# Optimization experiments

Measured on AMD Instinct MI355X. Metric: run time of the kernel, lower is better.

## Reference

```python
import jax
import jax.numpy as jnp
from jax import lax

D_MODEL = 4096
BATCH = 2
SEQ = 8192
DEPTH = 2

MEM_LEN = 256
N_MIXERS = 2
N_POOL_LAYERS = (DEPTH + N_MIXERS - 1) // N_MIXERS
N_NSA_LAYERS = DEPTH // N_MIXERS

POOL_WINDOWS = (2, 4, 8, 16)
POOL_GROUPS = len(POOL_WINDOWS)
POOL_GC = D_MODEL // POOL_GROUPS

HEAD_DIM = 128
NSA_HEADS = D_MODEL // HEAD_DIM
NSA_KV_GROUPS = 4
NSA_HPG = NSA_HEADS // NSA_KV_GROUPS
NSA_BRANCHES = 3
CMP_LEN = 32
CMP_STRIDE = 16
CMP_HIDDEN = 512
SEL_BLOCK = 64
N_SELECT = 16
WINDOW = 512
NSA_Q_BLOCK = 64
Q_WIDTH = NSA_HEADS * HEAD_DIM
KV_WIDTH = NSA_BRANCHES * 2 * NSA_KV_GROUPS * HEAD_DIM
GATE_WIDTH = NSA_BRANCHES * NSA_HEADS
NSA_IN_WIDTH = Q_WIDTH + KV_WIDTH + GATE_WIDTH
FORCED_SCORE = 1e6

XA_HEADS = 4
XA_WIDTH = XA_HEADS * HEAD_DIM

D_FF = 11008
CONV_WIDTH = 3

RMS_EPS = 1e-6
NEG_BIG = -1e30


def rmsnorm(x, g):
    xf = x.astype(jnp.float32)
    y = xf * lax.rsqrt(jnp.mean(xf * xf, axis=-1, keepdims=True) + RMS_EPS)
    return (y * g.astype(jnp.float32)).astype(x.dtype)


def alibi_slopes(n):
    return 2.0 ** (-8.0 * jnp.arange(1, n + 1, dtype=jnp.float32) / n)


def masked_softmax(s, mask):
    s = jnp.where(mask, s, NEG_BIG)
    m = jnp.max(s, axis=-1, keepdims=True)
    e = jnp.exp(s - m) * mask
    return e / jnp.maximum(jnp.sum(e, axis=-1, keepdims=True), 1e-30)


def pool_mixer(h, w, scale):
    B, S, D = h.shape
    hf = h.astype(jnp.float32)
    csum = jnp.cumsum(hf, axis=1)
    t1 = jnp.arange(1, S + 1, dtype=jnp.float32)
    parts = []
    for g, win in enumerate(POOL_WINDOWS):
        c = csum[..., g * POOL_GC:(g + 1) * POOL_GC]
        c_prev = jnp.pad(c, ((0, 0), (win, 0), (0, 0)))[:, :S]
        cnt = jnp.minimum(t1, float(win))
        parts.append((c - c_prev) / cnt[None, :, None])
    pooled = jnp.concatenate(parts, axis=-1)
    d = (pooled - hf).astype(h.dtype).reshape(B, S, POOL_GROUPS, POOL_GC)
    y = jnp.einsum('bsgc,gcd->bsgd', d, w).reshape(B, S, D)
    return y * scale


def compress_blocks(raw, pos, w1, b1, w2):
    B, S, G, dh = raw.shape
    ratio = CMP_LEN // CMP_STRIDE
    nch = S // CMP_STRIDE
    nc = nch - ratio + 1
    chunks = raw.reshape(B, nch, CMP_STRIDE, G, dh)
    blocks = jnp.concatenate([chunks[:, r:r + nc] for r in range(ratio)], axis=2)
    blocks = blocks + pos[None, None, :, None, :]
    flat = blocks.transpose(0, 1, 3, 2, 4).reshape(B, nc, G, CMP_LEN * dh)
    hid = jax.nn.gelu(flat @ w1 + b1)
    return hid @ w2


def nsa_mixer(h, w_in, w_out, cmp_pos, cmp_w1, cmp_b1, cmp_w2):
    B, S, _ = h.shape
    G, J, dh = NSA_KV_GROUPS, NSA_HPG, HEAD_DIM
    proj = h @ w_in
    q = proj[..., :Q_WIDTH].reshape(B, S, G, J, dh)
    kv = proj[..., Q_WIDTH:Q_WIDTH + KV_WIDTH].reshape(B, S, NSA_BRANCHES, 2, G, dh)
    gates = jax.nn.sigmoid(proj[..., Q_WIDTH + KV_WIDTH:].astype(jnp.float32)).reshape(B, S, NSA_BRANCHES, G, J)

    k_cmp = compress_blocks(kv[:, :, 0, 0], cmp_pos[0], cmp_w1[0], cmp_b1[0], cmp_w2[0])
    v_cmp = compress_blocks(kv[:, :, 0, 1], cmp_pos[1], cmp_w1[1], cmp_b1[1], cmp_w2[1])
    nc = k_cmp.shape[1]
    ns = S // SEL_BLOCK
    n_top = min(N_SELECT, ns)
    k_sel = kv[:, :, 1, 0].reshape(B, ns, SEL_BLOCK, G, dh).transpose(0, 3, 1, 2, 4)
    v_sel = kv[:, :, 1, 1].reshape(B, ns, SEL_BLOCK, G, dh).transpose(0, 3, 1, 2, 4)
    k_win = jnp.pad(kv[:, :, 2, 0], ((0, 0), (WINDOW, 0), (0, 0), (0, 0)))
    v_win = jnp.pad(kv[:, :, 2, 1], ((0, 0), (WINDOW, 0), (0, 0), (0, 0)))

    slope_b = alibi_slopes(NSA_HEADS).reshape(G, J)[None, :, :, None, None]
    scale = HEAD_DIM ** -0.5
    cmp_start = jnp.arange(nc) * CMP_STRIDE
    cmp_end = (cmp_start + CMP_LEN - 1).astype(jnp.float32)
    sel_start = jnp.arange(ns) * SEL_BLOCK
    overlap = ((cmp_start[:, None] < sel_start[None, :] + SEL_BLOCK)
               & (cmp_start[:, None] + CMP_LEN > sel_start[None, :])).astype(jnp.float32)
    blk_ids = jnp.arange(ns)
    bi = jnp.arange(B)[:, None, None, None]
    gi = jnp.arange(G)[None, :, None, None]
    sel_off = jnp.arange(SEL_BLOCK)
    win_off = jnp.arange(WINDOW + NSA_Q_BLOCK)
    QB = NSA_Q_BLOCK

    def block(qb):
        start = qb * QB
        t = start + jnp.arange(QB)
        tf = t.astype(jnp.float32)
        q_blk = lax.dynamic_slice_in_dim(q, start, QB, axis=1)
        g_blk = lax.dynamic_slice_in_dim(gates, start, QB, axis=1)
        d_c = tf[:, None] - cmp_end[None, :]
        s_c = jnp.einsum('bqgjd,bcgd->bgjqc', q_blk, k_cmp).astype(jnp.float32) * scale - slope_b * d_c
        p_c = masked_softmax(s_c, d_c >= 0)
        o_c = jnp.einsum('bgjqc,bcgd->bqgjd', p_c.astype(v_cmp.dtype), v_cmp)
        score = jnp.einsum('bgqc,cn->bgqn', jnp.sum(p_c, axis=2), overlap)
        cur = t // SEL_BLOCK
        forced = (blk_ids[None, :] == 0) | (blk_ids[None, :] == cur[:, None]) | (blk_ids[None, :] == cur[:, None] - 1)
        future = blk_ids[None, :] > cur[:, None]
        score = jnp.where(future, -1.0, jnp.where(forced, FORCED_SCORE, score))
        _, idx = lax.top_k(score, n_top)
        kg = k_sel[bi, gi, idx].reshape(B, G, QB, n_top * SEL_BLOCK, dh)
        vg = v_sel[bi, gi, idx].reshape(B, G, QB, n_top * SEL_BLOCK, dh)
        pos = (idx[..., None] * SEL_BLOCK + sel_off).reshape(B, G, QB, n_top * SEL_BLOCK)
        d_s = (t[None, None, :, None] - pos).astype(jnp.float32)[:, :, None]
        s_s = jnp.einsum('bqgjd,bgqkd->bgjqk', q_blk, kg).astype(jnp.float32) * scale - slope_b * d_s
        p_s = masked_softmax(s_s, d_s >= 0)
        o_s = jnp.einsum('bgjqk,bgqkd->bqgjd', p_s.astype(vg.dtype), vg)
        kw = lax.dynamic_slice_in_dim(k_win, start, WINDOW + QB, axis=1)
        vw = lax.dynamic_slice_in_dim(v_win, start, WINDOW + QB, axis=1)
        pos_w = start - WINDOW + win_off
        d_w = t[:, None] - pos_w[None, :]
        mask_w = (d_w >= 0) & (d_w < WINDOW) & (pos_w[None, :] >= 0)
        s_w = jnp.einsum('bqgjd,bkgd->bgjqk', q_blk, kw).astype(jnp.float32) * scale - slope_b * d_w.astype(jnp.float32)
        p_w = masked_softmax(s_w, mask_w)
        o_w = jnp.einsum('bgjqk,bkgd->bqgjd', p_w.astype(vw.dtype), vw)
        g = g_blk[..., None]
        o = g[:, :, 0] * o_c + g[:, :, 1] * o_s + g[:, :, 2] * o_w
        return o.astype(h.dtype)

    o = lax.map(block, jnp.arange(S // QB))
    o = o.transpose(1, 0, 2, 3, 4, 5).reshape(B, S, Q_WIDTH)
    return o @ w_out


def mem_cross_attn(h, memn, wq, wkv, wo):
    B, S, _ = h.shape
    M = memn.shape[1]
    q = (h @ wq).reshape(B, S, XA_HEADS, HEAD_DIM)
    kv = (memn @ wkv).reshape(B, M, 2, XA_HEADS, HEAD_DIM)
    k, v = kv[:, :, 0], kv[:, :, 1]
    s = jnp.einsum('bshd,bmhd->bhsm', q, k).astype(jnp.float32) * (HEAD_DIM ** -0.5)
    p = jax.nn.softmax(s, axis=-1)
    o = jnp.einsum('bhsm,bmhd->bshd', p.astype(v.dtype), v).reshape(B, S, XA_WIDTH)
    return o @ wo


def conv_ffn(h, w_gu, conv_w, conv_b, w_down):
    gu = h @ w_gu
    gate, up = gu[..., :D_FF], gu[..., D_FF:]
    gp = jnp.pad(gate, ((0, 0), (CONV_WIDTH - 1, 0), (0, 0)))
    gate = conv_w[0] * gp[:, :-2] + conv_w[1] * gp[:, 1:-1] + conv_w[2] * gp[:, 2:] + conv_b
    return (jax.nn.silu(gate) * up) @ w_down


def setup_inputs(seed: int = 0) -> dict:
    key = jax.random.key(seed)
    ks = jax.random.split(key, 24)
    f32 = jnp.float32

    def nrm(k, shape, s):
        return jax.random.normal(k, shape, f32) * s

    return {
        "x": nrm(ks[0], (BATCH, SEQ, D_MODEL), 1.0),
        "mem": nrm(ks[1], (BATCH, MEM_LEN, D_MODEL), 1.0),
        "ln_mix": 1.0 + nrm(ks[2], (DEPTH, 2, D_MODEL), 0.05),
        "ln_xa": 1.0 + nrm(ks[3], (DEPTH, 2, D_MODEL), 0.05),
        "ln_ffn": 1.0 + nrm(ks[4], (DEPTH, 2, D_MODEL), 0.05),
        "mem_norm": 1.0 + nrm(ks[5], (D_MODEL,), 0.05),
        "pool_w": nrm(ks[6], (N_POOL_LAYERS, POOL_GROUPS, POOL_GC, POOL_GC), POOL_GC ** -0.5),
        "pool_scale": 1.0 + nrm(ks[7], (N_POOL_LAYERS, D_MODEL), 0.1),
        "nsa_w_in": nrm(ks[8], (N_NSA_LAYERS, D_MODEL, NSA_IN_WIDTH), D_MODEL ** -0.5),
        "nsa_w_out": nrm(ks[9], (N_NSA_LAYERS, Q_WIDTH, D_MODEL), Q_WIDTH ** -0.5),
        "nsa_cmp_pos": nrm(ks[10], (N_NSA_LAYERS, 2, CMP_LEN, HEAD_DIM), 0.5),
        "nsa_cmp_w1": nrm(ks[11], (N_NSA_LAYERS, 2, CMP_LEN * HEAD_DIM, CMP_HIDDEN), (CMP_LEN * HEAD_DIM) ** -0.5),
        "nsa_cmp_b1": nrm(ks[12], (N_NSA_LAYERS, 2, CMP_HIDDEN), 0.01),
        "nsa_cmp_w2": nrm(ks[13], (N_NSA_LAYERS, 2, CMP_HIDDEN, HEAD_DIM), CMP_HIDDEN ** -0.5),
        "xa_wq": nrm(ks[14], (DEPTH, D_MODEL, XA_WIDTH), D_MODEL ** -0.5),
        "xa_wkv": nrm(ks[15], (DEPTH, D_MODEL, 2 * XA_WIDTH), D_MODEL ** -0.5),
        "xa_wo": nrm(ks[16], (DEPTH, XA_WIDTH, D_MODEL), XA_WIDTH ** -0.5),
        "ffn_w_gu": nrm(ks[17], (DEPTH, D_MODEL, 2 * D_FF), D_MODEL ** -0.5),
        "ffn_conv_w": nrm(ks[18], (DEPTH, CONV_WIDTH, D_FF), CONV_WIDTH ** -0.5),
        "ffn_conv_b": nrm(ks[19], (DEPTH, D_FF), 0.01),
        "ffn_w_down": nrm(ks[20], (DEPTH, D_FF, D_MODEL), D_FF ** -0.5),
    }


def reference(x, mem, ln_mix, ln_xa, ln_ffn, mem_norm, pool_w, pool_scale, nsa_w_in, nsa_w_out,
              nsa_cmp_pos, nsa_cmp_w1, nsa_cmp_b1, nsa_cmp_w2, xa_wq, xa_wkv, xa_wo,
              ffn_w_gu, ffn_conv_w, ffn_conv_b, ffn_w_down):
    memn = rmsnorm(mem, mem_norm)
    h = x
    for i in range(DEPTH):
        j = i // N_MIXERS
        a = rmsnorm(h, ln_mix[i, 0])
        if i % N_MIXERS == 0:
            a = pool_mixer(a, pool_w[j], pool_scale[j])
        else:
            a = nsa_mixer(a, nsa_w_in[j], nsa_w_out[j], nsa_cmp_pos[j], nsa_cmp_w1[j],
                          nsa_cmp_b1[j], nsa_cmp_w2[j])
        h = h + rmsnorm(a, ln_mix[i, 1])
        c = mem_cross_attn(rmsnorm(h, ln_xa[i, 0]), memn, xa_wq[i], xa_wkv[i], xa_wo[i])
        h = h + rmsnorm(c, ln_xa[i, 1])
        f = conv_ffn(rmsnorm(h, ln_ffn[i, 0]), ffn_w_gu[i], ffn_conv_w[i], ffn_conv_b[i], ffn_w_down[i])
        h = h + rmsnorm(f, ln_ffn[i, 1])
    return h
```

## Files before the change

kernel.hip:

```cpp
#include <hip/hip_runtime.h>
#include <cstdio>
#include <cstdint>

#ifndef MK_N_LAUNCHES
#define MK_N_LAUNCHES 1
#endif

#define GAS __attribute__((address_space(1)))
#define LAS __attribute__((address_space(3)))
typedef unsigned short bf16_t;
typedef short bf16x8 __attribute__((ext_vector_type(8)));
typedef short s16x4 __attribute__((ext_vector_type(4)));
typedef float f32x4 __attribute__((ext_vector_type(4)));
typedef float f32x2 __attribute__((ext_vector_type(2)));
typedef float f32x16 __attribute__((ext_vector_type(16)));
typedef unsigned u32x4 __attribute__((ext_vector_type(4)));
typedef unsigned u32x2 __attribute__((ext_vector_type(2)));

constexpr int NWAVES = 8, NTHR = 512;
constexpr int BATCH = 2, SEQ = 8192, DM = 4096, MTOK = BATCH * SEQ;
constexpr int MEMLEN = 256, MMEM = BATCH * MEMLEN;
constexpr int PGC = 1024;
constexpr int HD = 128, NSA_G = 4, NSA_J = 8;
constexpr int QW = 4096, KVW = 3072, GW_ = 96, NSA_INW = QW + KVW + GW_;
constexpr int NSA_INP = 7424;
constexpr int CMP_HID = 512, NCMP = 511, NSEL = 128;
constexpr int XAW = 512;
constexpr int DFF = 11008, DFF2 = 22016;
constexpr float RMS_EPS = 1e-6f;
constexpr float LOG2E = 1.4426950408889634f;
constexpr float QK_C2 = 1.4426950408889634f * 0.08838834764831845f;

constexpr size_t MiB = 1u << 20;
constexpr size_t WS_CTL = 0, CTL_ZERO_BYTES = 1 * MiB;
constexpr size_t WS_POOLW = 1 * MiB;
constexpr size_t WS_NSAIN = 9 * MiB;
constexpr size_t WS_NSAOUT = 67 * MiB;
constexpr size_t WS_CMPW1 = 99 * MiB;
constexpr size_t WS_CMPW2 = 107 * MiB;
constexpr size_t WS_XAQ = 108 * MiB;
constexpr size_t WS_XAKV = 116 * MiB;
constexpr size_t WS_XAO = 132 * MiB;
constexpr size_t WS_WGU = 140 * MiB;
constexpr size_t WS_WDN = 484 * MiB;
constexpr size_t WS_HN = 656 * MiB;
constexpr size_t WS_Y = 784 * MiB;
constexpr size_t WS_SSP = 912 * MiB;
constexpr size_t WS_XR = 916 * MiB;
constexpr size_t WS_CMPB = 916 * MiB + 512 * 1024;
constexpr size_t WS_MEMN = 917 * MiB;
constexpr size_t WS_KVMEM = 921 * MiB;
constexpr size_t WS_QX = 923 * MiB;
constexpr size_t WS_OX = 939 * MiB;
constexpr size_t WS_GU = 955 * MiB;
constexpr size_t WS_ACT = 1643 * MiB;
constexpr size_t WS_NQ = 1987 * MiB;
constexpr size_t WS_NKV = 2115 * MiB;
constexpr size_t WS_GATES = 2212 * MiB;
constexpr size_t WS_HID = 2218 * MiB;
constexpr size_t WS_KVC = 2226 * MiB;
constexpr size_t WS_NO = 2228 * MiB;
constexpr size_t WS_STASH = 2356 * MiB;
constexpr size_t WS_END = 2420 * MiB;
constexpr int CW_BAR = 4096;

constexpr int RING_BYTES = 131072;
constexpr int LDSCTL_OFF = RING_BYTES, MISC_OFF = LDSCTL_OFF + 320;
constexpr int LDS_BYTES = 147456;

#define LDS_WAIT() asm volatile("s_waitcnt lgkmcnt(0)" ::: "memory")
#define VM_WAIT() asm volatile("s_waitcnt vmcnt(0)" ::: "memory")
__device__ __forceinline__ unsigned cvtpk(float lo, float hi) { unsigned r; asm volatile("v_cvt_pk_bf16_f32 %0, %1, %2" : "=v"(r) : "v"(lo), "v"(hi)); return r; }
__device__ __forceinline__ float bflo(unsigned w) { return __uint_as_float(w << 16); }
__device__ __forceinline__ float bfhi(unsigned w) { return __uint_as_float(w & 0xffff0000u); }
__device__ __forceinline__ int otid() { int t; asm volatile("v_mov_b32 %0, %1" : "=v"(t) : "v"((int)threadIdx.x)); return t; }
__device__ __forceinline__ float wave_sum(float v) {
#pragma unroll
    for (int o = 1; o < 64; o <<= 1) v += __shfl_xor(v, o);
    return v;
}
#define DPPF(v, ctrl) __int_as_float(__builtin_amdgcn_update_dpp(__float_as_int(v), __float_as_int(v), (ctrl), 0xF, 0xF, false))
__device__ __forceinline__ float wave_max(float v) {
    v = fmaxf(v, DPPF(v, 0xB1)); v = fmaxf(v, DPPF(v, 0x4E)); v = fmaxf(v, DPPF(v, 0x141)); v = fmaxf(v, DPPF(v, 0x140));
    v = fmaxf(v, DPPF(v, 0x142)); v = fmaxf(v, DPPF(v, 0x143));
    return __int_as_float(__builtin_amdgcn_readlane(__float_as_int(v), 63));
}
__device__ __forceinline__ float sigmoidf_(float x) { return __builtin_amdgcn_rcpf(1.0f + __builtin_amdgcn_exp2f(-x * LOG2E)); }
__device__ __forceinline__ float gelu_tanh(float x) { const float u = 0.7978845608028654f * (x + 0.044715f * x * x * x); return x * __builtin_amdgcn_rcpf(1.0f + __builtin_amdgcn_exp2f(-2.0f * LOG2E * u)); }

#define XB_TMO      128
#define XB_XCNT(j)  (256  + 64 * (j))
#define XB_XSUB(j)  (1280 + 64 * (j))
#define XB_XGEN(j)  (2304 + 64 * (j))
#define XB_TOP      3328
#define XB_TOPGEN   3392
#define XCD_BAR_WORDS 3456
#define XB_SPIN_CAP (1u << 18)
__device__ __forceinline__ unsigned xb_ld(unsigned* p)              { return __hip_atomic_load(p, __ATOMIC_RELAXED, __HIP_MEMORY_SCOPE_AGENT); }
__device__ __forceinline__ unsigned xb_add(unsigned* p, unsigned v) { return __hip_atomic_fetch_add(p, v, __ATOMIC_RELAXED, __HIP_MEMORY_SCOPE_AGENT); }
__device__ __forceinline__ unsigned xb_xcc_id() { return (unsigned)__builtin_amdgcn_s_getreg((3 << 11) | 20) & 0xFu; }
#define XB_SPIN(cond, bar) do { unsigned _sp = 0; while (cond) { __builtin_amdgcn_s_sleep(1); \
    if ((++_sp & 255u) == 0u) { if (xb_ld(&(bar)[XB_TMO])) break; if (_sp > XB_SPIN_CAP) { atomicAdd(&(bar)[XB_TMO], 1u); break; } } } } while (0)
struct XcdBarrier { unsigned* bar; unsigned x; volatile LAS unsigned* st; };
__device__ __forceinline__ XcdBarrier xcd_barrier_post(unsigned* bar, volatile LAS unsigned* st) {
    XcdBarrier b; b.bar = bar; b.x = xb_xcc_id(); b.st = st;
    if (threadIdx.x == 0) (void)xb_add(&bar[XB_XCNT(b.x)], 1u);
    return b;
}
__device__ __forceinline__ void xcd_barrier_complete(unsigned* bar, unsigned x, unsigned& nloc, unsigned& nx) {
    const unsigned G = gridDim.x * gridDim.y * gridDim.z;
    unsigned sum, cnt, mine, sp = 0u;
    for (;;) {
        sum = 0u; cnt = 0u; mine = 0u;
#pragma unroll
        for (unsigned j = 0; j < 16; ++j) { const unsigned c = xb_ld(&bar[XB_XCNT(j)]); sum += c; cnt += (c > 0u) ? 1u : 0u; mine = (j == x) ? c : mine; }
        if (sum == G) break;
        __builtin_amdgcn_s_sleep(1);
        if ((++sp & 255u) == 0u) { if (xb_ld(&bar[XB_TMO])) break; if (sp > XB_SPIN_CAP) { atomicAdd(&bar[XB_TMO], 1u); break; } }
    }
    nloc = mine > 0u ? mine : 1u; nx = cnt > 0u ? cnt : 1u;
}
__device__ __forceinline__ void xcd_barrier(const XcdBarrier& b) {
    asm volatile("s_waitcnt vmcnt(0)" ::: "memory");
    __syncthreads();
    if (threadIdx.x == 0) {
        unsigned* bar = b.bar;
        __builtin_amdgcn_s_waitcnt(0);
        unsigned nloc = b.st[0], nx = b.st[1];
        if (nloc == 0u) { xcd_barrier_complete(bar, b.x, nloc, nx); b.st[0] = nloc; b.st[1] = nx; }
        const unsigned old = xb_add(&bar[XB_XSUB(b.x)], 1u);
        const unsigned gen = old / nloc;
        if (old + 1u == (gen + 1u) * nloc) {
            __builtin_amdgcn_fence(__ATOMIC_RELEASE, "agent");
            asm volatile("s_waitcnt vmcnt(0)" ::: "memory");
            const unsigned og = xb_add(&bar[XB_TOP], 1u);
            const unsigned tg = og / nx;
            if (og + 1u == (tg + 1u) * nx) xb_add(&bar[XB_TOPGEN], 1u);
            else XB_SPIN(xb_ld(&bar[XB_TOPGEN]) == tg, bar);
            __builtin_amdgcn_fence(__ATOMIC_ACQUIRE, "agent");
            xb_add(&bar[XB_XGEN(b.x)], 1u);
            asm volatile("s_waitcnt vmcnt(0)" ::: "memory");
        } else {
            XB_SPIN(xb_ld(&bar[XB_XGEN(b.x)]) == gen, bar);
            __builtin_amdgcn_fence(__ATOMIC_ACQUIRE, "agent");
            asm volatile("s_waitcnt vmcnt(0)" ::: "memory");
        }
    }
    __syncthreads();
}

// ... 132 lines not shown
#undef PG8_WAIT_L
#undef PG8_BAR
#undef PG8_SCHED
#undef PG8_APTR
#undef PG8_BPTR
}

__device__ __forceinline__ u32x4 pack8(const f32x4 a, const f32x4 b) { u32x4 w; w.x = cvtpk(a[0], a[1]); w.y = cvtpk(a[2], a[3]); w.z = cvtpk(b[0], b[1]); w.w = cvtpk(b[2], b[3]); return w; }

struct EpiPlain {
    bf16_t* O; int ldc; int split_cols; size_t split_stride;
    __device__ __forceinline__ void operator()(const f32x4 (&acc)[2][2][4][2], const Unit& u, int wr, int wc, int fr, int fq) const {
        const int row0 = u.pm * BM + wr * 64 + fr, col0 = u.pn * BM + wc * 32 + 8 * fq;
        bf16_t* Ob = O; if (split_cols) { const int tsp = (u.pn * BM) / split_cols; Ob = O + (size_t)tsp * split_stride - (size_t)tsp * split_cols; }
#pragma unroll
        for (int ai = 0; ai < 2; ++ai)
#pragma unroll
            for (int m = 0; m < 4; ++m) { bf16_t* rowp = Ob + (size_t)(row0 + ai * HALF + m * 16) * ldc + col0;
#pragma unroll
                for (int bj = 0; bj < 2; ++bj) *(u32x4*)(rowp + bj * HALF) = pack8(acc[ai][bj][m][0], acc[ai][bj][m][1]); }
    }
};
struct EpiGelu {
    bf16_t* O; int ldc; const float* bias; int split_cols; size_t split_stride;
    __device__ __forceinline__ void operator()(const f32x4 (&acc)[2][2][4][2], const Unit& u, int wr, int wc, int fr, int fq) const {
        const int row0 = u.pm * BM + wr * 64 + fr, col0 = u.pn * BM + wc * 32 + 8 * fq;
        const int tsp = (u.pn * BM) / split_cols; bf16_t* Ob = O + (size_t)tsp * split_stride - (size_t)tsp * split_cols;
        f32x4 bv[2][2];
#pragma unroll
        for (int bj = 0; bj < 2; ++bj)
#pragma unroll
            for (int n = 0; n < 2; ++n) bv[bj][n] = *(const f32x4*)(bias + col0 + bj * HALF + 4 * n);
#pragma unroll
        for (int ai = 0; ai < 2; ++ai)
#pragma unroll
            for (int m = 0; m < 4; ++m) { bf16_t* rowp = Ob + (size_t)(row0 + ai * HALF + m * 16) * ldc + col0;
#pragma unroll
                for (int bj = 0; bj < 2; ++bj) { f32x4 v0 = acc[ai][bj][m][0] + bv[bj][0], v1 = acc[ai][bj][m][1] + bv[bj][1];
#pragma unroll
                    for (int j = 0; j < 4; ++j) { v0[j] = gelu_tanh(v0[j]); v1[j] = gelu_tanh(v1[j]); }
                    *(u32x4*)(rowp + bj * HALF) = pack8(v0, v1); } }
    }
};
struct EpiY {
    bf16_t* O; int ldc; const float* colscale; float* ssp; int nsp;
    __device__ __forceinline__ void operator()(const f32x4 (&acc)[2][2][4][2], const Unit& u, int wr, int wc, int fr, int fq) const {
        const int row0 = u.pm * BM + wr * 64 + fr, col0 = u.pn * BM + wc * 32 + 8 * fq;
        f32x4 sv[2][2];
#pragma unroll
        for (int bj = 0; bj < 2; ++bj)
#pragma unroll
            for (int n = 0; n < 2; ++n) sv[bj][n] = colscale ? *(const f32x4*)(colscale + col0 + bj * HALF + 4 * n) : (f32x4){1.f, 1.f, 1.f, 1.f};
#pragma unroll
        for (int ai = 0; ai < 2; ++ai)
#pragma unroll
            for (int m = 0; m < 4; ++m) { const int row = row0 + ai * HALF + m * 16; bf16_t* rowp = O + (size_t)row * ldc + col0; float ss = 0.f;
#pragma unroll
                for (int bj = 0; bj < 2; ++bj) { const f32x4 v0 = acc[ai][bj][m][0] * sv[bj][0], v1 = acc[ai][bj][m][1] * sv[bj][1];
                    ss += (v0[0] * v0[0] + v0[1] * v0[1]) + (v0[2] * v0[2] + v0[3] * v0[3]) + (v1[0] * v1[0] + v1[1] * v1[1]) + (v1[2] * v1[2] + v1[3] * v1[3]);
                    *(u32x4*)(rowp + bj * HALF) = pack8(v0, v1); }
                ss += __shfl_xor(ss, 16); ss += __shfl_xor(ss, 32);
                if (fq == 0) ssp[(size_t)row * nsp + u.pn * 4 + wc] = ss; }
    }
};
struct EpiNsaIn {
    bf16_t* Q; bf16_t* KV; float* GT;
    __device__ __forceinline__ void operator()(const f32x4 (&acc)[2][2][4][2], const Unit& u, int wr, int wc, int fr, int fq) const {
        const int row0 = u.pm * BM + wr * 64 + fr, col0 = u.pn * BM + wc * 32 + 8 * fq;
#pragma unroll
        for (int ai = 0; ai < 2; ++ai)
#pragma unroll
            for (int m = 0; m < 4; ++m) { const int row = row0 + ai * HALF + m * 16;
#pragma unroll
                for (int bj = 0; bj < 2; ++bj) { const int col = col0 + bj * HALF; const f32x4 v0 = acc[ai][bj][m][0], v1 = acc[ai][bj][m][1];
                    if (u.pn < 16) { *(u32x4*)(Q + (size_t)row * QW + col) = pack8(v0, v1); }
                    else if (u.pn < 28) { const int idx = col - QW, br = idx >> 10, rem = idx & 1023, kvs = rem >> 9, gg = (rem >> 7) & 3, dh = rem & 127, b = row >> 13, s = row & (SEQ - 1);
                        *(u32x4*)(KV + ((size_t)((((br * 2 + kvs) * 2 + b) * 4 + gg)) * SEQ + s) * HD + dh) = pack8(v0, v1); }
                    else if (col < NSA_INW) { float* gp = GT + (size_t)row * GW_ + (col - QW - KVW); f32x4 a, c;
#pragma unroll
                        for (int j = 0; j < 4; ++j) { a[j] = sigmoidf_(v0[j]); c[j] = sigmoidf_(v1[j]); }
                        *(f32x4*)gp = a; *(f32x4*)(gp + 4) = c; } } }
    }
};
}

struct Args { const float* in[21]; float* out; unsigned char* ws; int ph_lo, ph_hi; };
struct Frame {
    LAS unsigned char* lds; volatile LAS unsigned* MISC; unsigned* ctl;
    int G, bid;
    unsigned char* ws; float* out;
};
enum { IN_X = 0, IN_MEM, IN_LN_MIX, IN_LN_XA, IN_LN_FFN, IN_MEM_NORM, IN_POOL_W, IN_POOL_SCALE, IN_NSA_W_IN, IN_NSA_W_OUT, IN_CMP_POS, IN_CMP_W1, IN_CMP_B1, IN_CMP_W2,
       IN_XA_WQ, IN_XA_WKV, IN_XA_WO, IN_FFN_WGU, IN_FFN_CONVW, IN_FFN_CONVB, IN_FFN_WDN };

template <int MODE>
__device__ __forceinline__ void p0_transpose_item(const float* W, int K, int N, bf16_t* WT, LAS float* scr, int item, int lane) {
    const int nblk = N / 32, kb = item / nblk, nb = item % nblk, k0 = 64 * kb, n0 = 32 * nb;
#pragma unroll 8
    for (int i = 0; i < 32; ++i) { const int kk = 2 * i + (lane >> 5); scr[kk * 33 + (lane & 31)] = W[(size_t)(k0 + kk) * N + n0 + (lane & 31)]; }
    LDS_WAIT(); asm volatile("" ::: "memory");
    int r0 = n0;
    if (MODE == 1) { const int up = n0 >= DFF ? 1 : 0, ch = n0 - up * DFF; r0 = (ch >> 7) * 256 + up * 128 + (ch & 127); }
    const int c = lane & 7;
#pragma unroll
    for (int j = 0; j < 4; ++j) { const int n = (lane >> 3) + 8 * j; const LAS float* s = scr + (8 * c) * 33 + n;
        u32x4 o; o.x = cvtpk(s[0 * 33], s[1 * 33]); o.y = cvtpk(s[2 * 33], s[3 * 33]); o.z = cvtpk(s[4 * 33], s[5 * 33]); o.w = cvtpk(s[6 * 33], s[7 * 33]);
        *(u32x4*)(WT + (size_t)(r0 + n) * K + k0 + 8 * c) = o; }
    LDS_WAIT(); asm volatile("" ::: "memory");
}
__device__ __forceinline__ float row_sumsq(const float* row, int lane) {
    const f32x4* xr = (const f32x4*)row + lane; float s = 0.f;
#pragma unroll
    for (int j = 0; j < 16; ++j) { const f32x4 v = xr[64 * j]; s += (v[0] * v[0] + v[1] * v[1]) + (v[2] * v[2] + v[3] * v[3]); }
    return wave_sum(s);
}
__device__ __forceinline__ void phase_p0(Frame& F, const Args& A) {
    const int tid = otid(), lane = tid & 63, wave = __builtin_amdgcn_readfirstlane(tid >> 6);
    LAS float* scr = (LAS float*)(F.lds + wave * 16384);
    const int gw = F.bid * NWAVES + wave, NGW = F.G * NWAVES;
    unsigned char* ws = F.ws;
    int it = gw;
#define P0_MAT(MODE, src, K_, N_, dst) do { const int n_ = ((K_) / 64) * ((N_) / 32); for (; it < n_; it += NGW) p0_transpose_item<MODE>((src), (K_), (N_), (bf16_t*)(dst), scr, it, lane); it -= n_; } while (0)
    for (int l = 0; l < 2; ++l) P0_MAT(1, A.in[IN_FFN_WGU] + (size_t)l * DM * DFF2, DM, DFF2, ws + WS_WGU + (size_t)l * DFF2 * DM * 2);
    for (int l = 0; l < 2; ++l) P0_MAT(0, A.in[IN_FFN_WDN] + (size_t)l * DFF * DM, DFF, DM, ws + WS_WDN + (size_t)l * DM * DFF * 2);
    P0_MAT(0, A.in[IN_NSA_W_IN], DM, NSA_INW, ws + WS_NSAIN);
    P0_MAT(0, A.in[IN_NSA_W_OUT], QW, DM, ws + WS_NSAOUT);
    for (int g = 0; g < 4; ++g) P0_MAT(0, A.in[IN_POOL_W] + (size_t)g * PGC * PGC, PGC, PGC, ws + WS_POOLW + (size_t)g * PGC * PGC * 2);
    for (int l = 0; l < 2; ++l) P0_MAT(0, A.in[IN_CMP_W1] + (size_t)l * 4096 * CMP_HID, 4096, CMP_HID, ws + WS_CMPW1 + (size_t)l * CMP_HID * 4096 * 2);
    for (int l = 0; l < 2; ++l) P0_MAT(0, A.in[IN_CMP_W2] + (size_t)l * CMP_HID * HD, CMP_HID, HD, ws + WS_CMPW2 + (size_t)l * HD * CMP_HID * 2);
    for (int l = 0; l < 2; ++l) P0_MAT(0, A.in[IN_XA_WQ] + (size_t)l * DM * XAW, DM, XAW, ws + WS_XAQ + (size_t)l * XAW * DM * 2);
    for (int l = 0; l < 2; ++l) P0_MAT(0, A.in[IN_XA_WKV] + (size_t)l * DM * 2 * XAW, DM, 2 * XAW, ws + WS_XAKV + (size_t)l * 2 * XAW * DM * 2);
    for (int l = 0; l < 2; ++l) P0_MAT(0, A.in[IN_XA_WO] + (size_t)l * XAW * DM, XAW, DM, ws + WS_XAO + (size_t)l * DM * XAW * 2);
#undef P0_MAT
    { u32x4* z = (u32x4*)(ws + WS_NSAIN + (size_t)NSA_INW * DM * 2); const int n16 = (NSA_INP - NSA_INW) * DM * 2 / 16;
      for (int i = gw * 64 + lane; i < n16; i += NGW * 64) z[i] = (u32x4){0u, 0u, 0u, 0u}; }
    for (int r = gw; r < MMEM; r += NGW) {
        const float* row = A.in[IN_MEM] + (size_t)r * DM; const float rs = 1.0f / sqrtf(row_sumsq(row, lane) * (1.0f / DM) + RMS_EPS);
        bf16_t* o = (bf16_t*)(ws + WS_MEMN) + (size_t)r * DM;
#pragma unroll
        for (int j = 0; j < 8; ++j) { const int c8 = (j * 64 + lane) * 8; const f32x4 a = *(const f32x4*)(row + c8), b = *(const f32x4*)(row + c8 + 4);
            const f32x4 ga = *(const f32x4*)(A.in[IN_MEM_NORM] + c8), gb = *(const f32x4*)(A.in[IN_MEM_NORM] + c8 + 4);
            *(u32x4*)(o + c8) = pg8::pack8(a * rs * ga, b * rs * gb); }
    }
    { float* part = (float*)(ws + WS_CMPB + 65536);
      for (int tk = gw; tk < 256; tk += NGW) { const int kv = tk >> 7, ng = (tk >> 4) & 7, ks = tk & 15, n = ng * 64 + lane;
          const float* pos = A.in[IN_CMP_POS] + (size_t)kv * 4096 + ks * 256; const float* w1 = A.in[IN_CMP_W1] + ((size_t)kv * 4096 + ks * 256) * CMP_HID + n; float s = 0.f;
#pragma unroll 8
          for (int k = 0; k < 256; ++k) s += pos[k] * w1[(size_t)k * CMP_HID];
          part[(kv * 16 + ks) * CMP_HID + n] = s; } }
    { float* xr = (float*)(ws + WS_XR);
      for (int r = gw; r < MTOK; r += NGW) { const float ss = row_sumsq(A.in[IN_X] + (size_t)r * DM, lane); if (lane == 0) xr[r] = 1.0f / sqrtf(ss * (1.0f / DM) + RMS_EPS); } }
}

__device__ __forceinline__ void phase_poolprep(Frame& F, const Args& A) {
    const float* X = A.in[IN_X]; const float* g0 = A.in[IN_LN_MIX]; const float* xr = (const float*)(F.ws + WS_XR); bf16_t* D0 = (bf16_t*)(F.ws + WS_HN);
    const int tid = otid();
    for (int ch = F.bid; ch < MTOK / 64; ch += F.G) {
        const int t0 = ch * 64, tin0 = t0 & (SEQ - 1);
#pragma unroll 1
        for (int qq = tid; qq < DM / 4; qq += NTHR) {
            const int c = 4 * qq, win = 2 << (c >> 10); const f32x4 gv = *(const f32x4*)(g0 + c);
            f32x4 s = (f32x4){0.f, 0.f, 0.f, 0.f};
            for (int i = win; i >= 1; --i) if (tin0 - i >= 0) s += *(const f32x4*)(X + (size_t)(t0 - i) * DM + c) * xr[t0 - i] * gv;
            for (int r = 0; r < 64; ++r) { const int t = t0 + r, tin = tin0 + r;
                const f32x4 av = *(const f32x4*)(X + (size_t)t * DM + c) * xr[t] * gv; s += av;
                if (tin >= win) s -= *(const f32x4*)(X + (size_t)(t - win) * DM + c) * xr[t - win] * gv;
                const float ic = 1.0f / (float)(tin + 1 < win ? tin + 1 : win);
                const f32x4 d = s * ic - av; u32x2 w; w.x = cvtpk(d[0], d[1]); w.y = cvtpk(d[2], d[3]);
                *(u32x2*)(D0 + (size_t)t * DM + c) = w; }
        }
    }
}

__device__ __forceinline__ void phase_resid(Frame& F, const float* hin, const float* g1, const float* g2) {
    const int tid = otid(), lane = tid & 63, wave = __builtin_amdgcn_readfirstlane(tid >> 6);
    const int gw = F.bid * NWAVES + wave, NGW = F.G * NWAVES;
    const bf16_t* Y = (const bf16_t*)(F.ws + WS_Y); const float* ssp = (const float*)(F.ws + WS_SSP); bf16_t* HN = (bf16_t*)(F.ws + WS_HN); float* hout = F.out;
    for (int row = gw; row < MTOK; row += NGW) {
        const float ss = wave_sum(ssp[(size_t)row * 64 + lane]); const float rs = 1.0f / sqrtf(ss * (1.0f / DM) + RMS_EPS);
        f32x4 hv[8][2]; float s2 = 0.f;
#pragma unroll
        for (int j = 0; j < 8; ++j) { const int c8 = (j * 64 + lane) * 8; const size_t off = (size_t)row * DM + c8;
            const u32x4 yw = *(const u32x4*)(Y + off); const f32x4 h0 = *(const f32x4*)(hin + off), h1 = *(const f32x4*)(hin + off + 4);
            const f32x4 ga = *(const f32x4*)(g1 + c8), gb = *(const f32x4*)(g1 + c8 + 4);
            const f32x4 y0 = (f32x4){bflo(yw.x), bfhi(yw.x), bflo(yw.y), bfhi(yw.y)}, y1 = (f32x4){bflo(yw.z), bfhi(yw.z), bflo(yw.w), bfhi(yw.w)};
            const f32x4 a = h0 + y0 * rs * ga, b = h1 + y1 * rs * gb;
            *(f32x4*)(hout + off) = a; *(f32x4*)(hout + off + 4) = b; hv[j][0] = a; hv[j][1] = b;
            s2 += (a[0] * a[0] + a[1] * a[1]) + (a[2] * a[2] + a[3] * a[3]) + (b[0] * b[0] + b[1] * b[1]) + (b[2] * b[2] + b[3] * b[3]); }
        if (g2) { const float r2 = 1.0f / sqrtf(wave_sum(s2) * (1.0f / DM) + RMS_EPS);
#pragma unroll
            for (int j = 0; j < 8; ++j) { const int c8 = (j * 64 + lane) * 8; const f32x4 ga = *(const f32x4*)(g2 + c8), gb = *(const f32x4*)(g2 + c8 + 4);
                *(u32x4*)(HN + (size_t)row * DM + c8) = pg8::pack8(hv[j][0] * r2 * ga, hv[j][1] * r2 * gb); } }
    }
}

__device__ __forceinline__ void unpack8(const u32x4 w, float (&f)[8]) { f[0] = bflo(w.x); f[1] = bfhi(w.x); f[2] = bflo(w.y); f[3] = bfhi(w.y); f[4] = bflo(w.z); f[5] = bfhi(w.z); f[6] = bflo(w.w); f[7] = bfhi(w.w); }
__device__ __forceinline__ void phase_act(Frame& F, const float* cw, const float* cb) {
    const bf16_t* GU = (const bf16_t*)(F.ws + WS_GU); bf16_t* ACT = (bf16_t*)(F.ws + WS_ACT);
    constexpr int NCG = DFF / 8, RCH = 32, TOTAL = (MTOK / RCH) * NCG;
    const int tid = otid();
    for (int it = F.bid * NTHR + tid; it < TOTAL; it += F.G * NTHR) {
        const int chunk = it / NCG, cg = it - chunk * NCG, ch = cg * 8, colg = (ch >> 7) * 256 + (ch & 127), colu = colg + 128;
        const int t0 = chunk * RCH, tin0 = t0 & (SEQ - 1);
        float w0[8], w1[8], w2[8], bb[8], g2[8], g1[8];
#pragma unroll
        for (int j = 0; j < 8; ++j) { w0[j] = cw[ch + j]; w1[j] = cw[DFF + ch + j]; w2[j] = cw[2 * DFF + ch + j]; bb[j] = cb[ch + j]; g2[j] = 0.f; g1[j] = 0.f; }
        if (tin0 >= 2) { unpack8(*(const u32x4*)(GU + (size_t)(t0 - 2) * DFF2 + colg), g2); unpack8(*(const u32x4*)(GU + (size_t)(t0 - 1) * DFF2 + colg), g1); }
#pragma unroll 2
        for (int r = 0; r < RCH; ++r) { const size_t ro = (size_t)(t0 + r) * DFF2; float gc[8], up[8], o[8];
            unpack8(*(const u32x4*)(GU + ro + colg), gc); unpack8(*(const u32x4*)(GU + ro + colu), up);
#pragma unroll
            for (int j = 0; j < 8; ++j) { const float z = w0[j] * g2[j] + w1[j] * g1[j] + w2[j] * gc[j] + bb[j]; o[j] = z * sigmoidf_(z) * up[j]; g2[j] = g1[j]; g1[j] = gc[j]; }
            u32x4 w; w.x = cvtpk(o[0], o[1]); w.y = cvtpk(o[2], o[3]); w.z = cvtpk(o[4], o[5]); w.w = cvtpk(o[6], o[7]);
            *(u32x4*)(ACT + (size_t)(t0 + r) * DFF + ch) = w; }
    }
}

__device__ __forceinline__ void phase_cmp2(Frame& F) {
    const int tid = otid(), lane = tid & 63, wave = __builtin_amdgcn_readfirstlane(tid >> 6);
    const int gw = F.bid * NWAVES + wave, NGW = F.G * NWAVES;
    const bf16_t* HID = (const bf16_t*)(F.ws + WS_HID); const bf16_t* W2 = (const bf16_t*)(F.ws + WS_CMPW2); bf16_t* KVC = (bf16_t*)(F.ws + WS_KVC);
    for (int r = gw; r < 2 * 4096; r += NGW) { const int kv = r >> 12;
        const bf16_t* h = HID + (size_t)r * CMP_HID; const bf16_t* wa = W2 + ((size_t)kv * HD + 2 * lane) * CMP_HID; const bf16_t* wb = wa + CMP_HID;
        float s0 = 0.f, s1 = 0.f;
#pragma unroll 4
        for (int k = 0; k < CMP_HID; k += 8) { float hf[8], a[8], b[8]; unpack8(*(const u32x4*)(h + k), hf); unpack8(*(const u32x4*)(wa + k), a); unpack8(*(const u32x4*)(wb + k), b);
#pragma unroll
            for (int j = 0; j < 8; ++j) { s0 += hf[j] * a[j]; s1 += hf[j] * b[j]; } }
        if ((r & 511) == 511) { s0 = 0.f; s1 = 0.f; }
        *(unsigned*)(KVC + (size_t)r * HD + 2 * lane) = cvtpk(s0, s1);
    }
}


namespace att {
constexpr int SHM = 16384;
constexpr int V_OFF = 0, K_OFF = 2 * SHM;
constexpr int SG_OFF = 65536, SL_OFF = SG_OFF + 16384, SELW_OFF = SL_OFF + 16384, TL_OFF = SELW_OFF + 512;
constexpr int ALF_OFF = TL_OFF + 1024;
constexpr float THR2 = 11.5f;
#define KSWZ(row, colB) ((row) * 256 + ((colB) ^ (((row) & 7) << 4)))
#define SBAR() __builtin_amdgcn_sched_barrier(0)
__device__ __forceinline__ int v_st(int k, int c) { const int kk = (k & ~0xC) | ((k & 4) << 1) | ((k & 8) >> 1); return ((kk >> 3) * 4 + (c >> 5)) * 512 + ((kk & 7) * 32 + (c & 31)) * 2; }
__device__ __forceinline__ int v_rd_base(int lane) { return ((lane & 3) << 3) | (((lane >> 2) & 3) << 6) | (((lane >> 4) & 1) << 5) | (((lane >> 5) & 1) << 8); }
constexpr int v_rd_off(int d0, int ks, int half) { return d0 * 512 + ks * 4096 + half * 2048; }
__device__ __forceinline__ int crow(int r, int hi) { return (r & 3) + 8 * (r >> 2) + 4 * hi; }

__device__ __forceinline__ void qkt(f32x16& p0, f32x16& p1, const LAS unsigned char* lds  , int r32, int hi, const bf16x8 (&qr)[8]) {
#pragma unroll
    for (int r = 0; r < 16; ++r) { p0[r] = 0.f; p1[r] = 0.f; }
    const LAS unsigned char* kb[4];
#pragma unroll
    for (int dd = 0; dd < 4; ++dd) kb[dd] = lds + KSWZ(r32, (dd * 16 + hi * 8) * 2);
#pragma unroll
    for (int d0 = 0; d0 < 8; ++d0) { const LAS unsigned char* a = kb[d0 & 3] + (d0 >> 2) * 128;
        const bf16x8 b0 = *(const LAS bf16x8*)a;
        const bf16x8 b1 = *(const LAS bf16x8*)(a + 32 * 256);
        p0 = __builtin_amdgcn_mfma_f32_32x32x16_bf16(b0, qr[d0], p0, 0, 0, 0);
        p1 = __builtin_amdgcn_mfma_f32_32x32x16_bf16(b1, qr[d0], p1, 0, 0, 0); }
}
__device__ __forceinline__ void pv_tile(f32x16 (&o)[4], int vb0  , bf16x8 pa0, bf16x8 pa1, bf16x8 pa2, bf16x8 pa3) {
#define TRRD(dst, off) asm volatile("ds_read_b64_tr_b16 %0, %1 offset:%2" : "=&v"(dst) : "v"(vb0), "i"(off) : "memory")
#define PV_D0(d0) do { s16x4 l0, l1, l2, l3, h0, h1, h2, h3; constexpr int b_ = v_rd_off(d0, 0, 0); \
        TRRD(l0, b_); TRRD(h0, b_ + 2048); TRRD(l1, b_ + 4096); TRRD(h1, b_ + 6144); TRRD(l2, b_ + 8192); TRRD(h2, b_ + 10240); TRRD(l3, b_ + 12288); TRRD(h3, b_ + 14336); \
        asm volatile("s_waitcnt lgkmcnt(0)" ::: "memory"); SBAR(); \
        o[d0] = __builtin_amdgcn_mfma_f32_32x32x16_bf16(pa0, (bf16x8){l0[0], l0[1], l0[2], l0[3], h0[0], h0[1], h0[2], h0[3]}, o[d0], 0, 0, 0); \
        o[d0] = __builtin_amdgcn_mfma_f32_32x32x16_bf16(pa1, (bf16x8){l1[0], l1[1], l1[2], l1[3], h1[0], h1[1], h1[2], h1[3]}, o[d0], 0, 0, 0); \
        o[d0] = __builtin_amdgcn_mfma_f32_32x32x16_bf16(pa2, (bf16x8){l2[0], l2[1], l2[2], l2[3], h2[0], h2[1], h2[2], h2[3]}, o[d0], 0, 0, 0); \
        o[d0] = __builtin_amdgcn_mfma_f32_32x32x16_bf16(pa3, (bf16x8){l3[0], l3[1], l3[2], l3[3], h3[0], h3[1], h3[2], h3[3]}, o[d0], 0, 0, 0); } while (0)
    PV_D0(0); PV_D0(1); PV_D0(2); PV_D0(3);
#undef PV_D0
#undef TRRD
}
__device__ __forceinline__ float red8(float v) {
    v += __int_as_float(__builtin_amdgcn_update_dpp(0, __float_as_int(v), 0xB1, 0xF, 0xF, true));
    v += __int_as_float(__builtin_amdgcn_update_dpp(0, __float_as_int(v), 0x4E, 0xF, 0xF, true));
    v += __int_as_float(__builtin_amdgcn_update_dpp(0, __float_as_int(v), 0x141, 0xF, 0xF, true));
    return v;
}
template <int MODE>
__device__ __forceinline__ void score_mod(f32x16& e0, f32x16& e1, int kidx, int t_row, float sl2, int hi, bool rowok) {
    if (MODE == 0) {
#pragma unroll
        for (int r = 0; r < 16; ++r) { e0[r] *= QK_C2; e1[r] *= QK_C2; }
        return;
    }
    constexpr int CS = (MODE == 1) ? 16 : 1;
    constexpr unsigned W = (MODE == 3) ? 512u : 0x7fffffffu;
    const int dqa = (MODE == 1) ? (t_row - 31 - 1024 * kidx - 64 * hi) : (t_row - kidx - 4 * hi);
    const int dqb = dqa - 32 * CS;
    const float slc = sl2 * (float)CS, ba = -sl2 * (float)dqa, bb = -sl2 * (float)dqb;
    const float NEG = -__builtin_inff();
#pragma unroll
    for (int r = 0; r < 16; ++r) { const int c = (r & 3) + 8 * (r >> 2);
        const float xa = fmaf(e0[r], QK_C2, fmaf(slc, (float)c, ba)), xb = fmaf(e1[r], QK_C2, fmaf(slc, (float)c, bb));
        e0[r] = (rowok && (unsigned)(dqa - CS * c) < W) ? xa : NEG;
        e1[r] = (rowok && (unsigned)(dqb - CS * c) < W) ? xb : NEG; }
// ... 290 lines not shown
    bf16_t* HN = (bf16_t*)(ws + WS_HN); bf16_t* Yb = (bf16_t*)(ws + WS_Y); float* SSP = (float*)(ws + WS_SSP);

    if (EN(0) && IN(0)) { for (int rep_ = 0; rep_ < REPS(0); ++rep_) { phase_p0(F, args); } SEAM(0); }
    if (EN(1) && IN(1)) {
        _Pragma("unroll 1") for (int rep_ = 0; rep_ < REPS(1); ++rep_) {
        {
            pg8::Gemm g{(const bf16_t*)(ws + WS_MEMN), (const bf16_t*)(ws + WS_XAKV), DM, DM, 0, 0}; pg8::StaticOrder S; S.init(MMEM, 2 * 2 * XAW, F.G, F.bid);
            pg8::EpiPlain E{(bf16_t*)(ws + WS_KVMEM), 2 * XAW, 2 * XAW, (size_t)MMEM * 2 * XAW};
            pg8::gemm_phase<pg8::EpiPlain>(F.lds, g, S, E);
        }
        phase_poolprep(F, args);
        {
            const int idx = F.bid * NTHR + otid();
            if (idx < 2 * CMP_HID) { const float* part = (const float*)(ws + WS_CMPB + 65536); float s = args.in[IN_CMP_B1][idx];
                for (int ks = 0; ks < 16; ++ks) s += part[((idx >> 9) * 16 + ks) * CMP_HID + (idx & 511)];
                ((float*)(ws + WS_CMPB))[idx] = s; }
        }
        }
        SEAM(1);
    }
#pragma unroll 1
    for (int L = 0; L < 2; ++L) {
        const int pb = 2 + 14 * L;
        const float* ln_mix = args.in[IN_LN_MIX] + (size_t)L * 2 * DM; const float* ln_xa = args.in[IN_LN_XA] + (size_t)L * 2 * DM; const float* ln_ffn = args.in[IN_LN_FFN] + (size_t)L * 2 * DM;
        if (L == 0) {
            if (EN(2) && IN(pb)) {
                _Pragma("unroll 1") for (int rep_ = 0; rep_ < REPS(2); ++rep_) {
                pg8::Gemm g{HN, (const bf16_t*)(ws + WS_POOLW), DM, PGC, 4, (size_t)PGC}; pg8::StaticOrder S; S.init(MTOK, DM, F.G, F.bid);
                pg8::EpiY E{Yb, DM, args.in[IN_POOL_SCALE], SSP, 64};
                pg8::gemm_phase<pg8::EpiY>(F.lds, g, S, E);
                }
                SEAM(pb);
            }
        } else {
            if (EN(3) && IN(pb)) {
                _Pragma("unroll 1") for (int rep_ = 0; rep_ < REPS(3); ++rep_) {
                pg8::Gemm g{HN, (const bf16_t*)(ws + WS_NSAIN), DM, DM, 0, 0}; pg8::StaticOrder S; S.init(MTOK, NSA_INP, F.G, F.bid);
                pg8::EpiNsaIn E{(bf16_t*)(ws + WS_NQ), (bf16_t*)(ws + WS_NKV), (float*)(ws + WS_GATES)};
                pg8::gemm_phase<pg8::EpiNsaIn>(F.lds, g, S, E);
                }
                SEAM(pb);
            }
            if (EN(4) && IN(pb + 1)) {
                _Pragma("unroll 1") for (int rep_ = 0; rep_ < REPS(4); ++rep_) {
                pg8::Gemm g{(const bf16_t*)(ws + WS_NKV), (const bf16_t*)(ws + WS_CMPW1), 2048, 4096, 2, (size_t)8 * SEQ * HD}; pg8::StaticOrder S; S.init(4096, 2 * CMP_HID, F.G, F.bid);
                pg8::EpiGelu E{(bf16_t*)(ws + WS_HID), CMP_HID, (const float*)(ws + WS_CMPB), CMP_HID, (size_t)4096 * CMP_HID};
                pg8::gemm_phase<pg8::EpiGelu>(F.lds, g, S, E);
                }
                SEAM(pb + 1);
            }
            if (EN(5) && IN(pb + 2)) { for (int rep_ = 0; rep_ < REPS(5); ++rep_) { phase_cmp2(F); } SEAM(pb + 2); }
            if (EN(6) && IN(pb + 3)) { for (int rep_ = 0; rep_ < REPS(6); ++rep_) { phase_nsa(F); } SEAM(pb + 3); }
            if (EN(7) && IN(pb + 4)) {
                _Pragma("unroll 1") for (int rep_ = 0; rep_ < REPS(7); ++rep_) {
                pg8::Gemm g{(const bf16_t*)(ws + WS_NO), (const bf16_t*)(ws + WS_NSAOUT), QW, QW, 0, 0}; pg8::StaticOrder S; S.init(MTOK, DM, F.G, F.bid);
                pg8::EpiY E{Yb, DM, nullptr, SSP, 64};
                pg8::gemm_phase<pg8::EpiY>(F.lds, g, S, E);
                }
                SEAM(pb + 4);
            }
        }
        if (EN(8) && IN(pb + 5)) { for (int rep_ = 0; rep_ < REPS(8); ++rep_) { phase_resid(F, L == 0 ? args.in[IN_X] : (const float*)F.out, ln_mix + DM, ln_xa); } SEAM(pb + 5); }
        if (EN(9) && IN(pb + 6)) {
            _Pragma("unroll 1") for (int rep_ = 0; rep_ < REPS(9); ++rep_) {
            pg8::Gemm g{HN, (const bf16_t*)(ws + WS_XAQ) + (size_t)L * XAW * DM, DM, DM, 0, 0}; pg8::StaticOrder S; S.init(MTOK, XAW, F.G, F.bid);
            pg8::EpiPlain E{(bf16_t*)(ws + WS_QX), XAW, 0, 0};
            pg8::gemm_phase<pg8::EpiPlain>(F.lds, g, S, E);
            }
            SEAM(pb + 6);
        }
        if (EN(10) && IN(pb + 7)) { for (int rep_ = 0; rep_ < REPS(10); ++rep_) { phase_xattn(F, L); } SEAM(pb + 7); }
        if (EN(11) && IN(pb + 8)) {
            _Pragma("unroll 1") for (int rep_ = 0; rep_ < REPS(11); ++rep_) {
            pg8::Gemm g{(const bf16_t*)(ws + WS_OX), (const bf16_t*)(ws + WS_XAO) + (size_t)L * DM * XAW, XAW, XAW, 0, 0}; pg8::StaticOrder S; S.init(MTOK, DM, F.G, F.bid);
            pg8::EpiY E{Yb, DM, nullptr, SSP, 64};
            pg8::gemm_phase<pg8::EpiY>(F.lds, g, S, E);
            }
            SEAM(pb + 8);
        }
        if (EN(12) && IN(pb + 9)) { for (int rep_ = 0; rep_ < REPS(12); ++rep_) { phase_resid(F, (const float*)F.out, ln_xa + DM, ln_ffn); } SEAM(pb + 9); }
        if (EN(13) && IN(pb + 10)) {
            _Pragma("unroll 1") for (int rep_ = 0; rep_ < REPS(13); ++rep_) {
            pg8::Gemm g{HN, (const bf16_t*)(ws + WS_WGU) + (size_t)L * DFF2 * DM, DM, DM, 0, 0}; pg8::StaticOrder S; S.init(MTOK, DFF2, F.G, F.bid);
            pg8::EpiPlain E{(bf16_t*)(ws + WS_GU), DFF2, 0, 0};
            pg8::gemm_phase<pg8::EpiPlain>(F.lds, g, S, E);
            }
            SEAM(pb + 10);
        }
        if (EN(14) && IN(pb + 11)) { for (int rep_ = 0; rep_ < REPS(14); ++rep_) { phase_act(F, args.in[IN_FFN_CONVW] + (size_t)L * 3 * DFF, args.in[IN_FFN_CONVB] + (size_t)L * DFF); } SEAM(pb + 11); }
        if (EN(15) && IN(pb + 12)) {
            _Pragma("unroll 1") for (int rep_ = 0; rep_ < REPS(15); ++rep_) {
            pg8::Gemm g{(const bf16_t*)(ws + WS_ACT), (const bf16_t*)(ws + WS_WDN) + (size_t)L * DM * DFF, DFF, DFF, 0, 0}; pg8::StaticOrder S; S.init(MTOK, DM, F.G, F.bid);
            pg8::EpiY E{Yb, DM, nullptr, SSP, 64};
            pg8::gemm_phase<pg8::EpiY>(F.lds, g, S, E);
            }
            SEAM(pb + 12);
        }
        if (EN(16) && IN(pb + 13)) { for (int rep_ = 0; rep_ < REPS(16); ++rep_) { phase_resid(F, (const float*)F.out, ln_ffn + DM, L == 0 ? args.in[IN_LN_MIX] + (size_t)2 * DM : nullptr); } SEAM(pb + 13); }
    }
#undef IN
#undef EN
#undef SEAM
}

extern "C" void kernel_launch(void* const* d_in, const int* in_sizes, int n_in, void* d_out, int out_size, void* d_ws, size_t ws_size, hipStream_t stream) {
    static int grid = 0;
    if (grid == 0) {
        if (n_in != 21 || in_sizes[0] != MTOK * DM || out_size != MTOK * DM || ws_size < WS_END) {
            fprintf(stderr, "kernel_launch: unexpected shapes (n_in %d, in0 %d, out %d, ws %zu; need ws >= %zu); nothing launched\n", n_in, n_in > 0 ? in_sizes[0] : -1, out_size, ws_size, (size_t)WS_END); grid = -1; return; }
        int dev = 0, cus = 0, per_cu = 0;
        if (hipGetDevice(&dev) != hipSuccess || hipDeviceGetAttribute(&cus, hipDeviceAttributeMultiprocessorCount, dev) != hipSuccess) { fprintf(stderr, "kernel_launch: device query failed\n"); grid = -1; return; }
        if (hipFuncSetAttribute((const void*)mk_fwd, hipFuncAttributeMaxDynamicSharedMemorySize, LDS_BYTES) != hipSuccess) { fprintf(stderr, "kernel_launch: hipFuncSetAttribute failed\n"); grid = -1; return; }
        if (hipOccupancyMaxActiveBlocksPerMultiprocessor(&per_cu, (const void*)mk_fwd, NTHR, LDS_BYTES) != hipSuccess || per_cu < 1)
            fprintf(stderr, "kernel_launch: note: occupancy query reports %d workgroups per CU\n", per_cu);
        (void)hipGetLastError();
        grid = cus;
    }
    if (grid < 0) return;
    if (hipMemsetAsync((char*)d_ws + WS_CTL, 0, CTL_ZERO_BYTES, stream) != hipSuccess) { fprintf(stderr, "kernel_launch: memset failed\n"); return; }
    Args a{};
    for (int i = 0; i < 21; ++i) a.in[i] = (const float*)d_in[i];
    a.out = (float*)d_out; a.ws = (unsigned char*)d_ws;
#if MK_N_LAUNCHES == 1
    a.ph_lo = 0; a.ph_hi = NPH;
    hipLaunchKernelGGL(mk_fwd, dim3(grid), dim3(NTHR), LDS_BYTES, stream, a);
#else
    for (int ph = 0; ph < NPH; ++ph) {
        if (ph >= 3 && ph <= 6) continue;
        a.ph_lo = ph; a.ph_hi = ph + 1;
        hipLaunchKernelGGL(mk_fwd, dim3(grid), dim3(NTHR), LDS_BYTES, stream, a);
    }
#endif
    const hipError_t le = hipPeekAtLastError();
    if (le != hipSuccess) fprintf(stderr, "kernel_launch: launch failed: %s\n", hipGetErrorName(le));
}
```

Measured before the change: 11.73 ms.

## Fuse causal depthwise conv and SiLU gating into gate/up GEMM epilogue

```diff
diff --git a/kernel.hip b/kernel.hip
--- a/kernel.hip
+++ b/kernel.hip
@@ -61,11 +61,14 @@
 constexpr size_t WS_KVC = 2226 * MiB;
 constexpr size_t WS_NO = 2228 * MiB;
 constexpr size_t WS_STASH = 2356 * MiB;
-constexpr size_t WS_END = 2420 * MiB;
+constexpr size_t WS_HALO = 2420 * MiB;
+constexpr size_t WS_EDGE = 2426 * MiB;
+constexpr size_t WS_END = 2438 * MiB;
 constexpr int CW_BAR = 4096;
 
 constexpr int RING_BYTES = 131072;
 constexpr int LDSCTL_OFF = RING_BYTES, MISC_OFF = LDSCTL_OFF + 320;
+constexpr int XCH_OFF = LDSCTL_OFF + 1024;
 constexpr int LDS_BYTES = 147456;
 
 #define LDS_WAIT() asm volatile("s_waitcnt lgkmcnt(0)" ::: "memory")
@@ -364,6 +367,50 @@
                         *(f32x4*)gp = a; *(f32x4*)(gp + 4) = c; } } }
     }
 };
+
+#define DPP4(dst, oldv, srcv, ctrl) do { _Pragma("unroll") for (int j_ = 0; j_ < 4; ++j_) dst[j_] = __int_as_float(__builtin_amdgcn_update_dpp(__float_as_int(oldv[j_]), __float_as_int(srcv[j_]), (ctrl), 0xF, 0xF, false)); } while (0)
+struct EpiGateUp {
+    bf16_t* ACT; const float* cw; const float* cb; float* HALO; float* EDGE; LAS unsigned char* lds;
+    __device__ __forceinline__ void operator()(const f32x4 (&acc)[2][2][4][2], const Unit& u, int wr, int wc, int fr, int fq) const {
+        const int chl = wc * 32 + 8 * fq, ch = u.pn * 128 + chl;
+        LAS float* XCH = (LAS float*)(lds + XCH_OFF);
+        if (fr >= 14) {
+#pragma unroll
+            for (int ai = 0; ai < 2; ++ai) { const int q = 2 * ai + wr; LAS float* x = XCH + ((q * 2 + (fr - 14)) * 128 + chl);
+                *(LAS f32x4*)x = acc[ai][0][3][0]; *(LAS f32x4*)(x + 4) = acc[ai][0][3][1];
+                if (q == 3) { float* hp = HALO + ((size_t)(u.pm * 2 + (fr - 14))) * DFF + ch; *(f32x4*)hp = acc[ai][0][3][0]; *(f32x4*)(hp + 4) = acc[ai][0][3][1]; } }
+        }
+        asm volatile("s_waitcnt lgkmcnt(0)" ::: "memory"); __builtin_amdgcn_s_barrier(); asm volatile("" ::: "memory");
+        const f32x4 w0a = *(const f32x4*)(cw + ch), w0b = *(const f32x4*)(cw + ch + 4), w1a = *(const f32x4*)(cw + DFF + ch), w1b = *(const f32x4*)(cw + DFF + ch + 4);
+        const f32x4 w2a = *(const f32x4*)(cw + 2 * DFF + ch), w2b = *(const f32x4*)(cw + 2 * DFF + ch + 4), bba = *(const f32x4*)(cb + ch), bbb = *(const f32x4*)(cb + ch + 4);
+        const bool seqstart = (u.pm & 31) == 0;
+        const f32x4 zero4 = (f32x4){0.f, 0.f, 0.f, 0.f};
+#pragma unroll
+        for (int ai = 0; ai < 2; ++ai) { const int q = 2 * ai + wr;
+            f32x4 r63a = zero4, r63b = zero4, r62a = zero4, r62b = zero4;
+            if (q > 0) { const LAS float* x = XCH + (((q - 1) * 2) * 128 + chl); r62a = *(const LAS f32x4*)x; r62b = *(const LAS f32x4*)(x + 4); r63a = *(const LAS f32x4*)(x + 128); r63b = *(const LAS f32x4*)(x + 132); }
+#pragma unroll
+            for (int m = 0; m < 4; ++m) {
+                const f32x4 ca = acc[ai][0][m][0], cb_ = acc[ai][0][m][1], ua = acc[ai][1][m][0], ub = acc[ai][1][m][1];
+                f32x4 x1a, x1b, x2a, x2b;
+                if (m == 0) { x1a = r63a; x1b = r63b; x2a = fr == 0 ? r62a : r63a; x2b = fr == 0 ? r62b : r63b; }
+                else { DPP4(x1a, zero4, acc[ai][0][m - 1][0], 0x121); DPP4(x1b, zero4, acc[ai][0][m - 1][1], 0x121); DPP4(x2a, zero4, acc[ai][0][m - 1][0], 0x122); DPP4(x2b, zero4, acc[ai][0][m - 1][1], 0x122); }
+                f32x4 p1a, p1b, p2a, p2b;
+                DPP4(p1a, x1a, ca, 0x111); DPP4(p1b, x1b, cb_, 0x111); DPP4(p2a, x2a, ca, 0x112); DPP4(p2b, x2b, cb_, 0x112);
+                const int lrow = ai * HALF + wr * 64 + m * 16 + fr;
+                if (q == 0 && m == 0 && fr < 2 && !seqstart) {
+                    float* ep = EDGE + ((size_t)((u.pm * 2 + fr) * 2)) * DFF + ch;
+                    *(f32x4*)ep = ca; *(f32x4*)(ep + 4) = cb_; *(f32x4*)(ep + DFF) = ua; *(f32x4*)(ep + DFF + 4) = ub;
+                } else {
+                    f32x4 za = w0a * p2a + w1a * p1a + w2a * ca + bba, zb = w0b * p2b + w1b * p1b + w2b * cb_ + bbb;
+#pragma unroll
+                    for (int j = 0; j < 4; ++j) { za[j] = za[j] * sigmoidf_(za[j]) * ua[j]; zb[j] = zb[j] * sigmoidf_(zb[j]) * ub[j]; }
+                    *(u32x4*)(ACT + (size_t)(u.pm * BM + lrow) * DFF + ch) = pack8(za, zb);
+                }
+            }
+        }
+    }
+};
 }
 
 struct Args { const float* in[21]; float* out; unsigned char* ws; int ph_lo, ph_hi; };
@@ -495,6 +542,25 @@
             for (int j = 0; j < 8; ++j) { const float z = w0[j] * g2[j] + w1[j] * g1[j] + w2[j] * gc[j] + bb[j]; o[j] = z * sigmoidf_(z) * up[j]; g2[j] = g1[j]; g1[j] = gc[j]; }
             u32x4 w; w.x = cvtpk(o[0], o[1]); w.y = cvtpk(o[2], o[3]); w.z = cvtpk(o[4], o[5]); w.w = cvtpk(o[6], o[7]);
             *(u32x4*)(ACT + (size_t)(t0 + r) * DFF + ch) = w; }
+    }
+}
+
+__device__ __forceinline__ void phase_actfix(Frame& F, const float* cw, const float* cb) {
+    const float* HALO = (const float*)(F.ws + WS_HALO); const float* EDGE = (const float*)(F.ws + WS_EDGE); bf16_t* ACT = (bf16_t*)(F.ws + WS_ACT);
+    constexpr int NC4 = DFF / 4, TOTAL = 64 * 2 * NC4;
+    const int tid = otid();
+    for (int it = F.bid * NTHR + tid; it < TOTAL; it += F.G * NTHR) {
+        const int c4 = it % NC4, pr = it / NC4, r = pr & 1, pm = pr >> 1, ch = 4 * c4;
+        if ((pm & 31) == 0) continue;
+        const float* e = EDGE + ((size_t)((pm * 2 + r) * 2)) * DFF + ch; const float* hprev = HALO + ((size_t)((pm - 1) * 2)) * DFF + ch;
+        const f32x4 cur = *(const f32x4*)e, up = *(const f32x4*)(e + DFF);
+        const f32x4 p1 = r == 0 ? *(const f32x4*)(hprev + DFF) : *(const f32x4*)(EDGE + ((size_t)((pm * 2) * 2)) * DFF + ch);
+        const f32x4 p2 = r == 0 ? *(const f32x4*)hprev : *(const f32x4*)(hprev + DFF);
+        f32x4 z = *(const f32x4*)(cw + ch) * p2 + *(const f32x4*)(cw + DFF + ch) * p1 + *(const f32x4*)(cw + 2 * DFF + ch) * cur + *(const f32x4*)(cb + ch);
+#pragma unroll
+        for (int j = 0; j < 4; ++j) z[j] = z[j] * sigmoidf_(z[j]) * up[j];
+        u32x2 w; w.x = cvtpk(z[0], z[1]); w.y = cvtpk(z[2], z[3]);
+        *(u32x2*)(ACT + (size_t)(pm * 256 + r) * DFF + ch) = w;
     }
 }
 
@@ -951,12 +1017,12 @@
         if (EN(13) && IN(pb + 10)) {
             _Pragma("unroll 1") for (int rep_ = 0; rep_ < REPS(13); ++rep_) {
             pg8::Gemm g{HN, (const bf16_t*)(ws + WS_WGU) + (size_t)L * DFF2 * DM, DM, DM, 0, 0}; pg8::StaticOrder S; S.init(MTOK, DFF2, F.G, F.bid);
-            pg8::EpiPlain E{(bf16_t*)(ws + WS_GU), DFF2, 0, 0};
-            pg8::gemm_phase<pg8::EpiPlain>(F.lds, g, S, E);
+            pg8::EpiGateUp E{(bf16_t*)(ws + WS_ACT), args.in[IN_FFN_CONVW] + (size_t)L * 3 * DFF, args.in[IN_FFN_CONVB] + (size_t)L * DFF, (float*)(ws + WS_HALO), (float*)(ws + WS_EDGE), F.lds};
+            pg8::gemm_phase<pg8::EpiGateUp>(F.lds, g, S, E);
             }
             SEAM(pb + 10);
         }
-        if (EN(14) && IN(pb + 11)) { for (int rep_ = 0; rep_ < REPS(14); ++rep_) { phase_act(F, args.in[IN_FFN_CONVW] + (size_t)L * 3 * DFF, args.in[IN_FFN_CONVB] + (size_t)L * DFF); } SEAM(pb + 11); }
+        if (EN(14) && IN(pb + 11)) { for (int rep_ = 0; rep_ < REPS(14); ++rep_) { phase_actfix(F, args.in[IN_FFN_CONVW] + (size_t)L * 3 * DFF, args.in[IN_FFN_CONVB] + (size_t)L * DFF); } SEAM(pb + 11); }
         if (EN(15) && IN(pb + 12)) {
             _Pragma("unroll 1") for (int rep_ = 0; rep_ < REPS(15); ++rep_) {
             pg8::Gemm g{(const bf16_t*)(ws + WS_ACT), (const bf16_t*)(ws + WS_WDN) + (size_t)L * DM * DFF, DFF, DFF, 0, 0}; pg8::StaticOrder S; S.init(MTOK, DM, F.G, F.bid);
```

After: 11.19 ms. -4.6%, faster.
